# Optimization experiments

Measured on AMD Instinct MI355X. Metric: run time of the kernel, lower is better.

## Reference

```python
"""Hybrid bidirectional encoder trunk (DEPTH layers) applied to two request batches with shared weights.

Inputs:
  x_prompt (BATCH, SEQ, D_MODEL), x_sample (DEC_BATCH, DEC_SEQ, D_MODEL), plus per-layer stacked weights.
Outputs:
  (y_prompt (BATCH, SEQ, D_MODEL), y_sample (DEC_BATCH, DEC_SEQ, D_MODEL)).

Per layer (sandwich RMSNorm around every sub-layer):
  x += 0.5 * post(SwiGLU_1(pre(x)))                      # macaron half-step FFN
  x += post(Mix(pre(x)))                                 # parallel gated token mixers
  x += 0.5 * post(SwiGLU_2(pre(x)))                      # macaron half-step FFN
Mix(u): one combined input projection -> [A: GQA + qk-RMSNorm + 2-D axial rotary,
  B: 2-D neighbourhood attention with relative-position bias, C: bidirectional chunked GLA,
  per-branch sigmoid gates]; each branch projected to D_MODEL, gated sum, one output projection.
"""
import jax, jax.numpy as jnp
from jax import lax
import numpy as np

D_MODEL = 2048
BATCH = 16
SEQ = 2048
DEPTH = 4
DEC_BATCH = 8
DEC_SEQ = 2048

GRID_W = 64
HEAD_DIM = 128
A_Q = D_MODEL // 2
A_HEADS = A_Q // HEAD_DIM
A_KV_HEADS = A_HEADS // 4
A_GROUP = A_HEADS // A_KV_HEADS
A_KV = A_KV_HEADS * HEAD_DIM
ROPE_THETA = 10000.0
Q_BLOCK = 128
B_W = D_MODEL // 4
B_HEADS = B_W // HEAD_DIM
NA_ROWS = 8
NA_COLS = 16
C_V = D_MODEL // 4
C_HEADS = 4
C_DV = C_V // C_HEADS
C_DK = C_DV // 2
C_K = C_HEADS * C_DK
C_RANK = 16
C_TAU = 16.0
C_CHUNK = 64
D_FF = 5632
EPS = 1e-6
N_BRANCH = 3

SPLITS = (A_Q, A_KV, A_KV,
          B_W, B_W, B_W,
          C_K, C_K, C_V, C_V,
          C_RANK, C_RANK,
          D_MODEL, D_MODEL, D_MODEL)
N_IN = sum(SPLITS)
SPLIT_IDX = tuple(int(i) for i in np.cumsum(SPLITS)[:-1])


def rms_norm(x, gain):
    x32 = x.astype(jnp.float32)
    y = x32 * lax.rsqrt(jnp.mean(x32 * x32, axis=-1, keepdims=True) + EPS)
    return (y * gain.astype(jnp.float32)).astype(x.dtype)


def swiglu(x, w_in, w_out):
    g, u = jnp.split(x @ w_in, 2, axis=-1)
    return (jax.nn.silu(g) * u) @ w_out


def axial_rope(n_tok):
    t = jnp.arange(n_tok)
    pos_r = (t // GRID_W).astype(jnp.float32)
    pos_c = (t % GRID_W).astype(jnp.float32)
    half = HEAD_DIM // 2
    inv = ROPE_THETA ** (-jnp.arange(0, half, 2, dtype=jnp.float32) / half)
    ang = jnp.concatenate([pos_r[:, None] * inv, pos_c[:, None] * inv], axis=-1)
    return jnp.cos(ang), jnp.sin(ang)


def apply_rope(x, cos, sin):
    xp = x.astype(jnp.float32).reshape(*x.shape[:-1], HEAD_DIM // 2, 2)
    x1, x2 = xp[..., 0], xp[..., 1]
    c = cos[None, :, None, :]
    s = sin[None, :, None, :]
    out = jnp.stack([x1 * c - x2 * s, x1 * s + x2 * c], axis=-1)
    return out.reshape(x.shape).astype(x.dtype)


def mixer_a(q, k, v, qk_gain, cos, sin):
    bsz, n_tok, _ = q.shape
    q = q.reshape(bsz, n_tok, A_HEADS, HEAD_DIM)
    k = k.reshape(bsz, n_tok, A_KV_HEADS, HEAD_DIM)
    v = v.reshape(bsz, n_tok, A_KV_HEADS, HEAD_DIM)
    q = apply_rope(rms_norm(q, qk_gain[0]), cos, sin)
    k = apply_rope(rms_norm(k, qk_gain[1]), cos, sin)
    n_blk = n_tok // Q_BLOCK
    qb_all = q.reshape(bsz, n_blk, Q_BLOCK, A_KV_HEADS, A_GROUP, HEAD_DIM).transpose(1, 0, 2, 3, 4, 5)
    scale = HEAD_DIM ** -0.5

    def block(qb):
        s = jnp.einsum('bqkgd,bskd->bkgqs', qb, k, preferred_element_type=jnp.float32) * scale
        p = jax.nn.softmax(s, axis=-1).astype(v.dtype)
        return jnp.einsum('bkgqs,bskd->bqkgd', p, v)

    o = lax.map(block, qb_all)
    return o.transpose(1, 0, 2, 3, 4, 5).reshape(bsz, n_tok, A_Q)


def mixer_b(q, k, v, rpb):
    bsz, n_tok, _ = q.shape
    rows = n_tok // GRID_W
    wr = min(NA_ROWS, rows)
    q = q.reshape(bsz, rows, GRID_W, B_HEADS, HEAD_DIM) * (HEAD_DIM ** -0.5)
    k = k.reshape(bsz, rows, GRID_W, B_HEADS, HEAD_DIM)
    v = v.reshape(bsz, rows, GRID_W, B_HEADS, HEAD_DIM)
    cols = jnp.arange(GRID_W)
    col_start = jnp.clip(cols - NA_COLS // 2, 0, GRID_W - NA_COLS)
    col_idx = col_start[:, None] + jnp.arange(NA_COLS)[None, :]
    dc = col_idx - cols[:, None] + (NA_COLS - 1)

    def row_block(r):
        rs = jnp.clip(r - wr // 2, 0, rows - wr)
        kb = lax.dynamic_slice_in_dim(k, rs, wr, axis=1)
        vb = lax.dynamic_slice_in_dim(v, rs, wr, axis=1)
        kw = kb[:, :, col_idx]
        vw = vb[:, :, col_idx]
        dr = rs + jnp.arange(wr) - r + (NA_ROWS - 1)
        bias = rpb[:, dr[:, None, None], dc[None, :, :]]
        qr = lax.dynamic_index_in_dim(q, r, axis=1, keepdims=False)
        s = jnp.einsum('bqhd,bwqjhd->bhqwj', qr, kw, preferred_element_type=jnp.float32)
        s = s + bias.transpose(0, 2, 1, 3)[None].astype(jnp.float32)
        p = jax.nn.softmax(s.reshape(bsz, B_HEADS, GRID_W, wr * NA_COLS), axis=-1)
        p = p.reshape(bsz, B_HEADS, GRID_W, wr, NA_COLS).astype(v.dtype)
        return jnp.einsum('bhqwj,bwqjhd->bqhd', p, vw)

    o = lax.map(row_block, jnp.arange(rows))
    return o.transpose(1, 0, 2, 3, 4).reshape(bsz, n_tok, B_W)


def gla_scan(q, k, v, g):
    bsz, n_tok, n_h, dk = q.shape
    dv = v.shape[-1]
    n_ch = n_tok // C_CHUNK

    def to_chunks(t):
        return t.reshape(bsz, n_ch, C_CHUNK, n_h, t.shape[-1]).transpose(1, 0, 3, 2, 4)

    mask = jnp.tril(jnp.ones((C_CHUNK, C_CHUNK), dtype=bool))

    def step(state, inp):
        qi, ki, vi, gi = inp
        b = jnp.cumsum(gi, axis=-2)
        diff = b[:, :, :, None, :] - b[:, :, None, :, :]
        decay = jnp.exp(jnp.where(mask[:, :, None], diff, -jnp.inf))
        attn = jnp.einsum('bhid,bhjd,bhijd->bhij', qi, ki, decay)
        o = jnp.einsum('bhij,bhjv->bhiv', attn, vi) + jnp.einsum('bhid,bhdv->bhiv', qi * jnp.exp(b), state)
        b_last = b[:, :, -1:, :]
        state = jnp.exp(b_last[:, :, 0, :, None]) * state + jnp.einsum('bhjd,bhjv->bhdv', ki * jnp.exp(b_last - b), vi)
        return state, o

    state0 = jnp.zeros((bsz, n_h, dk, dv), jnp.float32)
    _, o = lax.scan(step, state0, (to_chunks(q), to_chunks(k), to_chunks(v), to_chunks(g)))
    return o.transpose(1, 0, 3, 2, 4).reshape(bsz, n_tok, n_h, dv)


def mixer_c(xq, xk, xv, xog, lr_f, lr_b, w_decay, b_decay, onorm):
    bsz, n_tok, _ = xq.shape
    f32 = jnp.float32
    q = xq.astype(f32).reshape(bsz, n_tok, C_HEADS, C_DK) * (C_DK ** -0.5)
    k = xk.astype(f32).reshape(bsz, n_tok, C_HEADS, C_DK)
    v = xv.astype(f32).reshape(bsz, n_tok, C_HEADS, C_DV)

    def log_decay(lr, w2, b2):
        z = lr.astype(f32) @ w2.astype(f32) + b2.astype(f32)
        return (jax.nn.log_sigmoid(z) / C_TAU).reshape(bsz, n_tok, C_HEADS, C_DK)

    g_f = log_decay(lr_f, w_decay[0], b_decay[0])
    g_b = log_decay(lr_b, w_decay[1], b_decay[1])
    flip = lambda t: jnp.flip(t, axis=1)
    o_f = gla_scan(q, k, v, g_f)
    o_b = flip(gla_scan(flip(q), flip(k), flip(v), flip(g_b)))
    o = rms_norm(o_f + o_b, onorm).reshape(bsz, n_tok, C_V)
    o = o * jax.nn.silu(xog.astype(f32))
    return o.astype(xq.dtype)


def token_mixing(u, w_in, gate_bias, qk_norm_a, rpb_b, w_decay_c, b_decay_c, onorm_c,
                 w_br_a, w_br_b, w_br_c, w_out, cos, sin):
    proj = u @ w_in
    (aq, ak, av, bq, bk, bv, cq, ck, cv, cog, clf, clb, ga, gb, gc) = jnp.split(proj, SPLIT_IDX, axis=-1)
    ya = mixer_a(aq, ak, av, qk_norm_a, cos, sin) @ w_br_a
    yb = mixer_b(bq, bk, bv, rpb_b) @ w_br_b
    yc = mixer_c(cq, ck, cv, cog, clf, clb, w_decay_c, b_decay_c, onorm_c) @ w_br_c
    merged = (jax.nn.sigmoid(ga + gate_bias[0]) * ya
              + jax.nn.sigmoid(gb + gate_bias[1]) * yb
              + jax.nn.sigmoid(gc + gate_bias[2]) * yc)
    return merged @ w_out


def trunk(x, norm_gains, w_in, gate_bias, qk_norm_a, rpb_b, w_decay_c, b_decay_c, onorm_c,
          w_br_a, w_br_b, w_br_c, w_out, w_ffn1_in, w_ffn1_out, w_ffn2_in, w_ffn2_out):
    cos, sin = axial_rope(x.shape[1])
    for l in range(DEPTH):
        ng = norm_gains[l]
        x = x + 0.5 * rms_norm(swiglu(rms_norm(x, ng[0]), w_ffn1_in[l], w_ffn1_out[l]), ng[1])
        mix = token_mixing(rms_norm(x, ng[2]), w_in[l], gate_bias[l], qk_norm_a[l], rpb_b[l],
                           w_decay_c[l], b_decay_c[l], onorm_c[l], w_br_a[l], w_br_b[l], w_br_c[l],
                           w_out[l], cos, sin)
        x = x + rms_norm(mix, ng[3])
        x = x + 0.5 * rms_norm(swiglu(rms_norm(x, ng[4]), w_ffn2_in[l], w_ffn2_out[l]), ng[5])
    return x


def setup_inputs(seed: int = 0) -> dict:
    key = jax.random.key(seed)
    ks = jax.random.split(key, 20)
    f32 = jnp.float32

    def dense(k, shape, fan_in):
        return jax.random.normal(k, shape, f32) * (fan_in ** -0.5)

    return {
        "x_prompt": jax.random.normal(ks[0], (BATCH, SEQ, D_MODEL), f32),
        "x_sample": jax.random.normal(ks[1], (DEC_BATCH, DEC_SEQ, D_MODEL), f32),
        "norm_gains": 1.0 + 0.02 * jax.random.normal(ks[2], (DEPTH, 6, D_MODEL), f32),
        "w_in": dense(ks[3], (DEPTH, D_MODEL, N_IN), D_MODEL),
        "gate_bias": 0.02 * jax.random.normal(ks[4], (DEPTH, N_BRANCH, D_MODEL), f32),
        "qk_norm_a": 1.0 + 0.02 * jax.random.normal(ks[5], (DEPTH, 2, HEAD_DIM), f32),
        "rpb_b": 0.1 * jax.random.normal(ks[6], (DEPTH, B_HEADS, 2 * NA_ROWS - 1, 2 * NA_COLS - 1), f32),
        "w_decay_c": dense(ks[7], (DEPTH, 2, C_RANK, C_K), C_RANK),
        "b_decay_c": 0.1 * jax.random.normal(ks[8], (DEPTH, 2, C_K), f32),
        "onorm_c": 1.0 + 0.02 * jax.random.normal(ks[9], (DEPTH, C_DV), f32),
        "w_br_a": dense(ks[10], (DEPTH, A_Q, D_MODEL), A_Q),
        "w_br_b": dense(ks[11], (DEPTH, B_W, D_MODEL), B_W),
        "w_br_c": dense(ks[12], (DEPTH, C_V, D_MODEL), C_V),
        "w_out": dense(ks[13], (DEPTH, D_MODEL, D_MODEL), D_MODEL),
        "w_ffn1_in": dense(ks[14], (DEPTH, D_MODEL, 2 * D_FF), D_MODEL),
        "w_ffn1_out": dense(ks[15], (DEPTH, D_FF, D_MODEL), D_FF),
        "w_ffn2_in": dense(ks[16], (DEPTH, D_MODEL, 2 * D_FF), D_MODEL),
        "w_ffn2_out": dense(ks[17], (DEPTH, D_FF, D_MODEL), D_FF),
    }


def reference(x_prompt, x_sample, norm_gains, w_in, gate_bias, qk_norm_a, rpb_b, w_decay_c, b_decay_c,
              onorm_c, w_br_a, w_br_b, w_br_c, w_out, w_ffn1_in, w_ffn1_out, w_ffn2_in, w_ffn2_out):
    y_prompt = trunk(x_prompt, norm_gains, w_in, gate_bias, qk_norm_a, rpb_b, w_decay_c, b_decay_c, onorm_c,
                     w_br_a, w_br_b, w_br_c, w_out, w_ffn1_in, w_ffn1_out, w_ffn2_in, w_ffn2_out)
    y_sample = trunk(x_sample, norm_gains, w_in, gate_bias, qk_norm_a, rpb_b, w_decay_c, b_decay_c, onorm_c,
                     w_br_a, w_br_b, w_br_c, w_out, w_ffn1_in, w_ffn1_out, w_ffn2_in, w_ffn2_out)
    return (y_prompt, y_sample)
```

## Files before the change

### kernel.hip

```cpp
#include <hip/hip_runtime.h>
#include <cstdio>
#include <cstdint>
__device__ __forceinline__ void wg_sync() { __builtin_amdgcn_fence(__ATOMIC_RELEASE, "workgroup"); __builtin_amdgcn_s_barrier(); __builtin_amdgcn_fence(__ATOMIC_ACQUIRE, "workgroup"); }
#define __syncthreads() wg_sync()

#ifndef ONE_LAUNCH
#define ONE_LAUNCH 1
#endif
#ifndef WGM_FI
#define WGM_FI 4
#endif
#ifndef WGM_FO
#define WGM_FO 2
#endif
#ifndef WGM_M1
#define WGM_M1 4
#endif
#ifndef WGM_M45
#define WGM_M45 4
#endif
#ifndef ATT_DUP
#define ATT_DUP 0
#endif
#ifndef DUP_MASK
// ... 39 lines not shown
constexpr size_t WS_BIG = 385 * MiB;
constexpr size_t WS_PROJ = WS_BIG;
constexpr size_t WS_GATES = WS_BIG + 432 * MiB;
constexpr size_t WS_LR = WS_BIG + 1008 * MiB;
constexpr size_t WS_H = WS_BIG;
constexpr size_t WS_Y = WS_BIG + 528 * MiB;
constexpr size_t WS_OFB = WS_BIG + 1014 * MiB;
constexpr size_t WS_MG = WS_OFB + 48 * MiB;
constexpr size_t WS_RSTD = WS_MG + 192 * MiB;
constexpr size_t WS_OA = WS_RSTD + 1 * MiB;
constexpr int LDOM = 2048, OM_B = 1024, OM_C = 1536;
constexpr size_t WS_END = WS_OA + 192 * MiB;
constexpr int CW_Q = 32768;
static_assert(WS_Y + (size_t)M * D * 4 <= WS_LR, "Y inside GATES region");
constexpr int CW_BAR = 4096;
constexpr int CW_KRDY = 49152;
constexpr size_t ROPE_OFF = 524288;

__device__ __forceinline__ unsigned cvt_pk_bf16(float lo, float hi) { unsigned r; asm volatile("v_cvt_pk_bf16_f32 %0, %1, %2" : "=v"(r) : "v"(lo), "v"(hi)); return r; }
__device__ __forceinline__ float bflo(unsigned w) { return __uint_as_float(w << 16); }
__device__ __forceinline__ float bfhi(unsigned w) { return __uint_as_float(w & 0xffff0000u); }
__device__ __forceinline__ float bf2f(bf16_t v) { return __uint_as_float(((unsigned)v) << 16); }
__device__ __forceinline__ bf16_t f2bf(float f) { unsigned u = __float_as_uint(f); return (bf16_t)((u + 0x7fffu + ((u >> 16) & 1u)) >> 16); }
__device__ __forceinline__ float wave_sum(float v) {
#pragma unroll
    for (int o = 1; o < 64; o <<= 1) v += __shfl_xor(v, o);
    return v;
}
__device__ __forceinline__ float wave_max(float v) {
#pragma unroll
    for (int o = 1; o < 64; o <<= 1) v = fmaxf(v, __shfl_xor(v, o));
    return v;
}
__device__ __forceinline__ int opaque_tid() { int t = threadIdx.x; asm volatile("" : "+v"(t)); return t; }
__device__ __forceinline__ unsigned char* opq(unsigned char* p) { asm volatile("" : "+s"(p)); return p; }
__device__ __forceinline__ const float* lds_ptr(volatile LAS unsigned long long* tab, int i) { const unsigned long long v = tab[i];
    const unsigned lo = __builtin_amdgcn_readfirstlane((unsigned)v), hi = __builtin_amdgcn_readfirstlane((unsigned)(v >> 32)); return (const float*)(((unsigned long long)hi << 32) | lo); }
#define LDS_WAIT() asm volatile("s_waitcnt lgkmcnt(0)" ::: "memory")
#define VM_WAIT() asm volatile("s_waitcnt vmcnt(0)" ::: "memory")

namespace pg8 {
constexpr int BM = 256, BK = 64, HALF = 128, HTB = HALF * BK * 2, STAGE_BYTES = 8 * HTB, NXCD = 8;
__host__ __device__ __forceinline__ int lds_byte(int r, int c) { const int st = (r >> 4) * 2 + (c >> 5), rr = r & 15, cc = c & 31, ob = rr * 64 + cc * 2; return st * 1024 + (ob ^ (((ob >> 9) & 1) << 5)); }
__host__ __device__ __forceinline__ void stage_rc(int b, int& R, int& C) { const int st = b / 1024, sb = b % 1024, swz = sb ^ (((sb >> 9) & 1) << 5); R = (st >> 1) * 16 + swz / 64; C = (st & 1) * 32 + (swz % 64) / 2; }
__host__ __device__ __forceinline__ int perm32(int rho) { const int n = rho >> 4, i = rho & 15; return 8 * (i >> 2) + 4 * n + (i & 3); }

struct Unit { int pm, pn; };
struct Gemm { const bf16_t* A; const bf16_t* Bt; int M, N, K, lda; };

struct StaticOrder {
// ... 548 lines not shown
    constexpr int I_BA = (D / 32) * (1024 / 64);
    constexpr int I_BB = (D / 32) * (512 / 64);
    constexpr int I_WO = (D / 32) * (D / 64);
    constexpr int NITEMS = I_IN + 2 * I_FI + 2 * I_FO + I_BA + 2 * I_BB + I_WO;
    for (int it = gw; it < NITEMS; it += NGW) {
        int r = it;
        if (r < I_IN) { const int nb = r % (NIN_PAD / 32), kb = r / (NIN_PAD / 32); const int d0 = nb * 32;
            const int src = d0 < 4608 ? d0 : (d0 < 10752 ? d0 + 32 : (d0 < 10784 ? 4608 + (d0 - 10752) : -1));
            transpose_item(w.w_in, NIN, D, kb * 64, src, (bf16_t*)(ws + WS_WIN), d0, scr, lane, w.ng + 2 * D); continue; } r -= I_IN;
        if (r < 2 * I_FI) { const int which = r / I_FI; r -= which * I_FI; const int nb = r % (2 * FF / 32), kb = r / (2 * FF / 32); const int d0 = nb * 32;
            const int t = d0 >> 8, within = d0 & 255; const int src = within < 128 ? 128 * t + within : FF + 128 * t + (within - 128);
            transpose_item(which ? w.f2i : w.f1i, 2 * FF, D, kb * 64, src, (bf16_t*)(ws + (which ? WS_WF2I : WS_WF1I)), d0, scr, lane, w.ng + (which ? 4 * D : 0)); continue; } r -= 2 * I_FI;
        if (r < 2 * I_FO) { const int which = r / I_FO; r -= which * I_FO; const int nb = r % (D / 32), kb = r / (D / 32);
            transpose_item(which ? w.f2o : w.f1o, D, FF, kb * 64, nb * 32, (bf16_t*)(ws + (which ? WS_WF2O : WS_WF1O)), nb * 32, scr, lane); continue; } r -= 2 * I_FO;
        if (r < I_BA) { const int nb = r % (D / 32), kb = r / (D / 32);
            transpose_item(w.w_bra, D, 1024, kb * 64, nb * 32, (bf16_t*)(ws + WS_WBRA), nb * 32, scr, lane, nullptr, LDOM); continue; } r -= I_BA;
        if (r < 2 * I_BB) { const int which = r / I_BB; r -= which * I_BB; const int nb = r % (D / 32), kb = r / (D / 32);
            transpose_item(which ? w.w_brc : w.w_brb, D, 512, kb * 64, nb * 32, (bf16_t*)(ws + WS_WBRA) + (which ? OM_C : OM_B), nb * 32, scr, lane, nullptr, LDOM); continue; } r -= 2 * I_BB;
        { const int nb = r % (D / 32), kb = r / (D / 32);
            transpose_item(w.w_out, D, D, kb * 64, nb * 32, (bf16_t*)(ws + WS_WOUT), nb * 32, scr, lane); }
    }
}
__device__ __forceinline__ void phase_norm(bf16_t* XB, const bf16_t* Y, float* RSTD, float* OUT, const float* gpost, float coef, int gw, int NGW, int lane) {
    for (int m = gw; m < M; m += NGW) {
        const u32x2* xr = (const u32x2*)(XB + (size_t)m * D) + lane; const u32x2* yr = (const u32x2*)(Y + (size_t)m * D) + lane;
        f32x4 x[8], y[8]; float s = 0.f;
#pragma unroll
        for (int j = 0; j < 8; ++j) { const u32x2 t = yr[64 * j], q = xr[64 * j]; y[j] = (f32x4){bflo(t.x), bfhi(t.x), bflo(t.y), bfhi(t.y)}; x[j] = (f32x4){bflo(q.x), bfhi(q.x), bflo(q.y), bfhi(q.y)};
            s += (y[j].x * y[j].x + y[j].y * y[j].y) + (y[j].z * y[j].z + y[j].w * y[j].w); }
        const float rstd = coef * (1.0f / sqrtf(wave_sum(s) * (1.0f / D) + EPS));
        float s2 = 0.f;
#pragma unroll
        for (int j = 0; j < 8; ++j) { const f32x4 g = ((const f32x4*)gpost)[lane + 64 * j]; x[j] = x[j] + y[j] * g * rstd; s2 += (x[j].x * x[j].x + x[j].y * x[j].y) + (x[j].z * x[j].z + x[j].w * x[j].w); }
        if (OUT) { f32x4* xo = (f32x4*)(OUT + (size_t)m * D) + lane;
#pragma unroll
            for (int j = 0; j < 8; ++j) xo[64 * j] = x[j];
        } else {
            u32x2* o8 = (u32x2*)(XB + (size_t)m * D) + lane;
#pragma unroll
            for (int j = 0; j < 8; ++j) { u32x2 w; w.x = cvt_pk_bf16(x[j].x, x[j].y); w.y = cvt_pk_bf16(x[j].z, x[j].w); o8[64 * j] = w; }
            const float r2 = 1.0f / sqrtf(wave_sum(s2) * (1.0f / D) + EPS);
            if (lane == 0) RSTD[m] = r2;
        }
    }
}
__device__ __forceinline__ void prep_k(bf16_t* PROJ, const float* qk_gain  , const f32x2* cs  , int gw, int NGW, int lane) {
    const float gk0 = qk_gain[128 + 2 * lane], gk1 = qk_gain[128 + 2 * lane + 1];
    for (int m0 = gw; m0 < M; m0 += 4 * NGW) {
        unsigned v[4][2]; f32x2 c_s[4];
#pragma unroll
        for (int i = 0; i < 4; ++i) { const int m = m0 + i * NGW; if (m < M) { const int t = m & (SEQ - 1), pr = t >> 6, pc = t & 63;
            const unsigned* row = (const unsigned*)(PROJ + (size_t)m * NPROJ + C_AK); v[i][0] = row[lane]; v[i][1] = row[64 + lane]; c_s[i] = cs[((lane < 32) ? pr : pc) * 32 + (lane & 31)]; } }
#pragma unroll
        for (int i = 0; i < 4; ++i) { const int m = m0 + i * NGW; if (m < M) { unsigned* row = (unsigned*)(PROJ + (size_t)m * NPROJ + C_AK);
#pragma unroll
            for (int h = 0; h < 2; ++h) { const float x1 = bflo(v[i][h]), x2 = bfhi(v[i][h]);
                const float rstd = 1.0f / sqrtf(wave_sum(x1 * x1 + x2 * x2) * (1.0f / 128.0f) + EPS);
                const float n1 = x1 * rstd * gk0, n2 = x2 * rstd * gk1;
                row[h * 64 + lane] = cvt_pk_bf16(n1 * c_s[i].x - n2 * c_s[i].y, n1 * c_s[i].y + n2 * c_s[i].x); } } }
    }
}
__device__ __forceinline__ void tr_pair(unsigned base, int pitch, int row0, int col0, int lane, s16x4& lo, s16x4& hi) {
    const int g = lane >> 4, i = lane & 15;
    const unsigned addr = base + (unsigned)((row0 + 4 * g + (i >> 2)) * pitch + (col0 + 4 * (i & 3)) * 2);
    asm volatile("ds_read_b64_tr_b16 %0, %1" : "=&v"(lo) : "v"(addr) : "memory");
    asm volatile("ds_read_b64_tr_b16 %0, %1" : "=&v"(hi) : "v"(addr + (unsigned)(16 * pitch)) : "memory");
}
#define TR_JOIN(L, H) ((bf16x8){L[0], L[1], L[2], L[3], H[0], H[1], H[2], H[3]})
__device__ __forceinline__ bf16x8 pack8(const float* x) { u32x4 w; w.x = cvt_pk_bf16(x[0], x[1]); w.y = cvt_pk_bf16(x[2], x[3]); w.z = cvt_pk_bf16(x[4], x[5]); w.w = cvt_pk_bf16(x[6], x[7]); return *reinterpret_cast<bf16x8*>(&w); }
__device__ __forceinline__ void na_unit(const bf16_t* PROJ, bf16_t* OB  , LAS unsigned char* lds, int u) {
    const int tid = opaque_tid(), lane = tid & 63, w = __builtin_amdgcn_readfirstlane(tid >> 6);
    constexpr int PV = 272, O_V = 0, O_RPB = 2 * 64 * PV;
    LAS float* rpbs = (LAS float*)(lds + O_RPB);
    const unsigned lbase = (unsigned)(uintptr_t)lds;
    const int ib = w & 3, vh = w >> 2;
    {
        int lane_o = lane; asm volatile("" : "+v"(lane_o));
        const int g = lane_o >> 4, li = lane_o & 15;
        const int r = u & 31, h = (u >> 5) & 3, b = u >> 7;
        const int rs = min(max(r - 4, 0), 24);
        const int c = 16 * ib + li, cs0 = min(max(c - 8, 0), 48);
        const size_t tq = (size_t)b * SEQ + r * 64 + c;
        bf16x8 qf[4];
#pragma unroll
        for (int ks = 0; ks < 4; ++ks) qf[ks] = *(const bf16x8*)(PROJ + tq * NPROJ + C_BQ + h * 128 + 32 * ks + 8 * g);
        int jbv[4], dcv[4];
#pragma unroll
        for (int rr = 0; rr < 4; ++rr) { const int km = 4 * g + rr; jbv[rr] = (cs0 + 15 - km) >> 4; dcv[rr] = 16 * jbv[rr] + km - c + 15; }
        f32x4 o[4];
#pragma unroll
        for (int vt = 0; vt < 4; ++vt) o[vt] = (f32x4){0.f, 0.f, 0.f, 0.f};
        float m_run = -1e30f, l_run = 0.f;
        const int sr = tid >> 4, sc = (tid & 15) * 8;
        const int jlo = ib > 1 ? ib - 1 : 0, jhi = ib < 2 ? ib + 1 : 3;
        bf16x8 kf[4][4], vr0, vr1;
#define NA_LOADK(kr_) do { const size_t kt_ = (size_t)b * SEQ + (size_t)(rs + (kr_)) * 64; \
            _Pragma("unroll") for (int jb = 0; jb < 4; ++jb) if (jb >= jlo && jb <= jhi) { const bf16_t* kp = PROJ + (kt_ + 16 * jb + li) * NPROJ + C_BK + h * 128 + 8 * g; \
                _Pragma("unroll") for (int ks = 0; ks < 4; ++ks) kf[jb][ks] = *(const bf16x8*)(kp + 32 * ks); } } while (0)
#define NA_LOADV(kr_) do { const size_t kt_ = (size_t)b * SEQ + (size_t)(rs + (kr_)) * 64; \
            vr0 = *(const bf16x8*)(PROJ + (kt_ + sr) * NPROJ + C_BV + h * 128 + sc); vr1 = *(const bf16x8*)(PROJ + (kt_ + sr + 32) * NPROJ + C_BV + h * 128 + sc); } while (0)
        NA_LOADV(0); NA_LOADK(0);
        for (int kr = 0; kr < 8; ++kr) {
            *(LAS bf16x8*)(lds + O_V + (kr & 1) * 64 * PV + sr * PV + sc * 2) = vr0; *(LAS bf16x8*)(lds + O_V + (kr & 1) * 64 * PV + (sr + 32) * PV + sc * 2) = vr1;
            if (kr + 1 < 8) NA_LOADV(kr + 1);
            f32x4 s[4];
#pragma unroll
            for (int jb = 0; jb < 4; ++jb) { s[jb] = (f32x4){0.f, 0.f, 0.f, 0.f};
                if (jb >= jlo && jb <= jhi) {
#pragma unroll
                    for (int ks = 0; ks < 4; ++ks) s[jb] = __builtin_amdgcn_mfma_f32_16x16x32_bf16(kf[jb][ks], qf[ks], s[jb], 0, 0, 0); } }
            if (kr + 1 < 8) NA_LOADK(kr + 1);
            const int dr = rs + kr - r + 7;
            float mx = -1e30f;
#pragma unroll
            for (int rr = 0; rr < 4; ++rr) { const float bias = rpbs[(h * 15 + dr) * 31 + dcv[rr]];
#pragma unroll
                for (int jb = 0; jb < 4; ++jb) { const float v = (jb == jbv[rr]) ? s[jb][rr] * 0.088388347648318440f + bias : -1e30f; s[jb][rr] = v; mx = fmaxf(mx, v); } }
            mx = fmaxf(mx, __shfl_xor(mx, 16)); mx = fmaxf(mx, __shfl_xor(mx, 32));
            const float m_new = fmaxf(m_run, mx), alpha = __expf(m_run - m_new);
            m_run = m_new;
            float ps = 0.f;
#pragma unroll
            for (int jb = 0; jb < 4; ++jb)
#pragma unroll
                for (int rr = 0; rr < 4; ++rr) { const float p = (jb == jbv[rr]) ? __expf(s[jb][rr] - m_new) : 0.f; s[jb][rr] = p; ps += p; }
            l_run = l_run * alpha + ps;
            bf16x8 pfr[2];
#pragma unroll
            for (int ss = 0; ss < 2; ++ss) { const float t[8] = {s[2 * ss][0], s[2 * ss][1], s[2 * ss][2], s[2 * ss][3], s[2 * ss + 1][0], s[2 * ss + 1][1], s[2 * ss + 1][2], s[2 * ss + 1][3]}; pfr[ss] = pack8(t); }
            __syncthreads();
            s16x4 vl[4][2], vhh[4][2];
            {
                const unsigned vbase = lbase + O_V + (unsigned)((kr & 1) * 64 * PV + (4 * g + (li >> 2)) * PV + (64 * vh + 4 * (li & 3)) * 2);
                asm volatile("ds_read_b64_tr_b16 %0, %16 offset:0\n\t"
                         "ds_read_b64_tr_b16 %1, %16 offset:4352\n\t"
                         "ds_read_b64_tr_b16 %2, %16 offset:8704\n\t"
                         "ds_read_b64_tr_b16 %3, %16 offset:13056\n\t"
                         "ds_read_b64_tr_b16 %4, %16 offset:32\n\t"
                         "ds_read_b64_tr_b16 %5, %16 offset:4384\n\t"
                         "ds_read_b64_tr_b16 %6, %16 offset:8736\n\t"
                         "ds_read_b64_tr_b16 %7, %16 offset:13088\n\t"
                         "ds_read_b64_tr_b16 %8, %16 offset:64\n\t"
                         "ds_read_b64_tr_b16 %9, %16 offset:4416\n\t"
                         "ds_read_b64_tr_b16 %10, %16 offset:8768\n\t"
                         "ds_read_b64_tr_b16 %11, %16 offset:13120\n\t"
                         "ds_read_b64_tr_b16 %12, %16 offset:96\n\t"
                         "ds_read_b64_tr_b16 %13, %16 offset:4448\n\t"
                         "ds_read_b64_tr_b16 %14, %16 offset:8800\n\t"
                         "ds_read_b64_tr_b16 %15, %16 offset:13152\n\t"
                         "s_waitcnt lgkmcnt(0)"
                         : "=&v"(vl[0][0]), "=&v"(vhh[0][0]), "=&v"(vl[0][1]), "=&v"(vhh[0][1]), "=&v"(vl[1][0]), "=&v"(vhh[1][0]), "=&v"(vl[1][1]), "=&v"(vhh[1][1]), "=&v"(vl[2][0]), "=&v"(vhh[2][0]), "=&v"(vl[2][1]), "=&v"(vhh[2][1]), "=&v"(vl[3][0]), "=&v"(vhh[3][0]), "=&v"(vl[3][1]), "=&v"(vhh[3][1])
                         : "v"(vbase) : "memory");
            }
            __builtin_amdgcn_sched_barrier(0);
#pragma unroll
            for (int vt = 0; vt < 4; ++vt) { o[vt] = o[vt] * alpha;
#pragma unroll
                for (int ss = 0; ss < 2; ++ss) o[vt] = __builtin_amdgcn_mfma_f32_16x16x32_bf16(TR_JOIN(vl[vt][ss], vhh[vt][ss]), pfr[ss], o[vt], 0, 0, 0); }
        }
#undef NA_LOADK
#undef NA_LOADV
        l_run += __shfl_xor(l_run, 16); l_run += __shfl_xor(l_run, 32);
        const float inv = 1.0f / l_run;
#pragma unroll
        for (int vt = 0; vt < 4; ++vt) { u32x2 ov; ov.x = cvt_pk_bf16(o[vt].x * inv, o[vt].y * inv); ov.y = cvt_pk_bf16(o[vt].z * inv, o[vt].w * inv);
            *(u32x2*)(OB + tq * LDOM + h * 128 + 64 * vh + 16 * vt + 4 * g) = ov; }
        __syncthreads();
    }
}
__device__ __forceinline__ void na_load_bias(const float* rpb, LAS unsigned char* lds) {
    const int tid = opaque_tid(); LAS float* rpbs = (LAS float*)(lds + 2 * 64 * 272);
    __syncthreads();
    for (int i = tid; i < 4 * 15 * 31; i += 512) rpbs[i] = rpb[i];
    __syncthreads();
}
__device__ __forceinline__ float logsig16(float z) { return (fminf(z, 0.f) - __logf(1.0f + __expf(-fabsf(z)))) * (1.0f / 16.0f); }
__device__ __forceinline__ void gla_seq_unit(const bf16_t* PROJ, const float* LR, const float* w_decay  , const float* b_decay  , bf16_t* OFB, bf16_t* OC, const float* onorm,
                                             LAS unsigned char* lds, int b, int h) {
    const int tid = opaque_tid(), lane = tid & 63, w = __builtin_amdgcn_readfirstlane(tid >> 6);
    constexpr int P64 = 144, PV = 272;
    constexpr int O_Q = 0, O_K = 9216, O_KH = 18432, O_V = 27648, O_S = 45056, O_DEC = 63488, O_W2 = 63744;
    const unsigned lbase = (unsigned)(uintptr_t)lds;
    const int ib = w & 3, vh = w >> 2, g = lane >> 4, li = lane & 15;
    LAS float* w2s = (LAS float*)(lds + O_W2);
    LAS float* gns = (LAS float*)(lds + 68608);
    __syncthreads(); if (tid < 128) gns[tid] = onorm[tid];
    LAS float* red = (LAS float*)(lds + 68096);
  for (int dir = 0; dir < 2; ++dir) {
    __syncthreads();
// ... 217 lines not shown
        if (IN(P_M1)) { PENV;
            unsigned char* ws = WSP();
            pg8::Gemm g{(const bf16_t*)(ws + WS_XN), (const bf16_t*)(ws + WS_WIN), M, NIN_PAD, D, D}; pg8::StaticOrder S; S.init(M, NIN_PAD, G, wg, WGM_M1);
            pg8::EpiProj E{(bf16_t*)(ws + WS_PROJ), (u32x4*)(ws + WS_GATES), (float*)(ws + WS_LR), INP(4) + (size_t)l * 3 * D, (const float*)(ws + WS_RSTD)};
            pg8::gemm_phase<pg8::EpiProj, pg8::StaticOrder, true, true>(lds, g, S, E);
            if ((DUP_MASK >> P_M1) & 1u) pg8::gemm_phase<pg8::EpiProj, pg8::StaticOrder, true, true>(lds, g, S, E);
            SEAM(gp0 + P_M1);
        }
        if (IN(P_ATT)) { PENV;
            unsigned char* ws = WSP(); bf16_t* PROJ = (bf16_t*)(ws + WS_PROJ);
            {
                const int tid_k = opaque_tid(), lane_k = tid_k & 63, gw_k = wg * 8 + __builtin_amdgcn_readfirstlane(tid_k >> 6);
                prep_k(PROJ, INP(5) + (size_t)l * 256, (const f32x2*)(ws + WS_CTL + ROPE_OFF), gw_k, G * 8, lane_k);
                asm volatile("s_waitcnt vmcnt(0)" ::: "memory"); __syncthreads();
                if (threadIdx.x == 0) { __builtin_amdgcn_fence(__ATOMIC_RELEASE, "agent"); asm volatile("s_waitcnt vmcnt(0)" ::: "memory");
                    __hip_atomic_fetch_add((unsigned*)(ws + WS_CTL) + CW_KRDY + 64 * l, 1u, __ATOMIC_RELAXED, __HIP_MEMORY_SCOPE_AGENT); }
            }
            bool k_ready = false;
            const int ngrp = (G % 8 == 0) ? 8 : 1, xg = wg % ngrp, slot = wg / ngrp, per = G / ngrp;
            for (int gu = slot; gu < 96 / ngrp; gu += per) { const int U = xg * (96 / ngrp) + gu;
                gla_seq_unit(PROJ, (const float*)(ws + WS_LR), INP(7) + (size_t)l * 2 * 16 * 256, INP(8) + (size_t)l * 512, (bf16_t*)(ws + WS_OFB), (bf16_t*)(ws + WS_OA) + OM_C, INP(9) + (size_t)l * 128, lds, U >> 2, U & 3); }
            na_load_bias(INP(6) + (size_t)l * 4 * 15 * 31, lds);
            unsigned* head = (unsigned*)(ws + WS_CTL) + CW_Q + (l * 8 + xg) * 64;
            const int n_att = 1536 / ngrp, n_na = 3072 / ngrp;
            LAS unsigned* qslot = (LAS unsigned*)(lds + MISC_OFF + 64);
            for (;;) {
                __syncthreads();
                if (threadIdx.x == 0) *qslot = __hip_atomic_fetch_add(head, 1u, __ATOMIC_RELAXED, __HIP_MEMORY_SCOPE_AGENT);
                __syncthreads();
                const int idx = __builtin_amdgcn_readfirstlane((int)*(volatile LAS unsigned*)qslot);
                if (idx >= n_att * (1 + ATT_DUP) + n_na) break;
                if (idx < n_att * (1 + ATT_DUP)) { const int idx0 = idx; const int idx = idx0 % n_att;
                    const int rnd = idx >> 5, mem = idx & 31, grp = (ngrp == 8) ? rnd * 8 + xg : rnd;
                    const int b = grp >> 1, kvh = grp & 1, h = kvh * 4 + (mem >> 3), qb = mem & 7;
                    const size_t rowq = (size_t)b * SEQ + qb * 256, rowk = (size_t)b * SEQ;
                    bf16_t* Qp = PROJ + rowq * NPROJ + C_AQ + h * 128;
                    if (!k_ready) {
                        if (threadIdx.x == 0) { unsigned* kc = (unsigned*)(ws + WS_CTL) + CW_KRDY + 64 * l; unsigned sp = 0u;
                            while (__hip_atomic_load(kc, __ATOMIC_RELAXED, __HIP_MEMORY_SCOPE_AGENT) < (unsigned)G && ++sp < XB_SPIN_CAP) __builtin_amdgcn_s_sleep(1);
                            __builtin_amdgcn_fence(__ATOMIC_ACQUIRE, "agent"); asm volatile("s_waitcnt vmcnt(0)" ::: "memory"); }
                        __syncthreads(); k_ready = true; }
                    att::attn_dense_body(Qp, PROJ + rowk * NPROJ + C_AK + kvh * 128, PROJ + rowk * NPROJ + C_AV + kvh * 128, (bf16_t*)(ws + WS_OA) + rowq * LDOM + h * 128, SEQ, (char*)lds_raw + 49152, INP(5) + (size_t)l * 256, (const f32x2*)(ws + WS_CTL + ROPE_OFF), qb * 256);
                } else {
                    na_unit(PROJ, (bf16_t*)(ws + WS_OA) + OM_B, lds, xg * n_na + (idx - n_att * (1 + ATT_DUP)));
                }
            }
            SEAM(gp0 + P_GLA);
// ... 57 lines not shown
```

Baseline: 34.67 ms.

## Batch four query rows per neighbourhood-attention unit, pipeline norm loads, DPP wave sum

The neighbourhood-attention unit now processes four query rows per work item, with each wave handling two rows. This lets the K/V rows loaded into registers and LDS be reused across overlapping neighbourhood windows, so fewer units are dispatched and redundant K/V loads are cut. The residual-norm phase is restructured to double-buffer the loads of the next row while processing the current one, using wider 16-byte accesses with the gain hoisted. wave_sum switches from shuffle-xor to DPP plus readlane. The trade-offs are higher register pressure and per-row activity checks that waste some MFMA slots at the edges.

Measured after the change: 34.18 ms. About the same (-1.4%).

```diff
diff --git a/kernel.hip b/kernel.hip
--- a/kernel.hip
+++ b/kernel.hip
@@ -85,10 +85,11 @@
 __device__ __forceinline__ float bfhi(unsigned w) { return __uint_as_float(w & 0xffff0000u); }
 __device__ __forceinline__ float bf2f(bf16_t v) { return __uint_as_float(((unsigned)v) << 16); }
 __device__ __forceinline__ bf16_t f2bf(float f) { unsigned u = __float_as_uint(f); return (bf16_t)((u + 0x7fffu + ((u >> 16) & 1u)) >> 16); }
+template <int CTRL> __device__ __forceinline__ float dpp_f(float v) { return __int_as_float(__builtin_amdgcn_update_dpp(0, __float_as_int(v), CTRL, 0xF, 0xF, true)); }
 __device__ __forceinline__ float wave_sum(float v) {
-#pragma unroll
-    for (int o = 1; o < 64; o <<= 1) v += __shfl_xor(v, o);
-    return v;
+    v += dpp_f<0xB1>(v); v += dpp_f<0x4E>(v); v += dpp_f<0x141>(v); v += dpp_f<0x140>(v);
+    const int b = __float_as_int(v);
+    return (__int_as_float(__builtin_amdgcn_readlane(b, 0)) + __int_as_float(__builtin_amdgcn_readlane(b, 16))) + (__int_as_float(__builtin_amdgcn_readlane(b, 32)) + __int_as_float(__builtin_amdgcn_readlane(b, 48)));
 }
 __device__ __forceinline__ float wave_max(float v) {
 #pragma unroll
@@ -683,27 +684,38 @@
     }
 }
 __device__ __forceinline__ void phase_norm(bf16_t* XB, const bf16_t* Y, float* RSTD, float* OUT, const float* gpost, float coef, int gw, int NGW, int lane) {
-    for (int m = gw; m < M; m += NGW) {
-        const u32x2* xr = (const u32x2*)(XB + (size_t)m * D) + lane; const u32x2* yr = (const u32x2*)(Y + (size_t)m * D) + lane;
-        f32x4 x[8], y[8]; float s = 0.f;
-#pragma unroll
-        for (int j = 0; j < 8; ++j) { const u32x2 t = yr[64 * j], q = xr[64 * j]; y[j] = (f32x4){bflo(t.x), bfhi(t.x), bflo(t.y), bfhi(t.y)}; x[j] = (f32x4){bflo(q.x), bfhi(q.x), bflo(q.y), bfhi(q.y)};
-            s += (y[j].x * y[j].x + y[j].y * y[j].y) + (y[j].z * y[j].z + y[j].w * y[j].w); }
-        const float rstd = coef * (1.0f / sqrtf(wave_sum(s) * (1.0f / D) + EPS));
-        float s2 = 0.f;
-#pragma unroll
-        for (int j = 0; j < 8; ++j) { const f32x4 g = ((const f32x4*)gpost)[lane + 64 * j]; x[j] = x[j] + y[j] * g * rstd; s2 += (x[j].x * x[j].x + x[j].y * x[j].y) + (x[j].z * x[j].z + x[j].w * x[j].w); }
-        if (OUT) { f32x4* xo = (f32x4*)(OUT + (size_t)m * D) + lane;
-#pragma unroll
-            for (int j = 0; j < 8; ++j) xo[64 * j] = x[j];
-        } else {
-            u32x2* o8 = (u32x2*)(XB + (size_t)m * D) + lane;
-#pragma unroll
-            for (int j = 0; j < 8; ++j) { u32x2 w; w.x = cvt_pk_bf16(x[j].x, x[j].y); w.y = cvt_pk_bf16(x[j].z, x[j].w); o8[64 * j] = w; }
-            const float r2 = 1.0f / sqrtf(wave_sum(s2) * (1.0f / D) + EPS);
-            if (lane == 0) RSTD[m] = r2;
-        }
-    }
+    f32x4 g[8];
+#pragma unroll
+    for (int j = 0; j < 4; ++j) { g[2 * j] = *(const f32x4*)(gpost + 512 * j + 8 * lane); g[2 * j + 1] = *(const f32x4*)(gpost + 512 * j + 8 * lane + 4); }
+#define NRM_LOAD(X, Yq, m_) do { const u32x4* xr_ = (const u32x4*)(XB + (size_t)(m_) * D) + lane; const u32x4* yr_ = (const u32x4*)(Y + (size_t)(m_) * D) + lane; \
+        _Pragma("unroll") for (int j = 0; j < 4; ++j) { Yq[j] = yr_[64 * j]; X[j] = xr_[64 * j]; } } while (0)
+#define NRM_UNP(q_, lo, hi) do { lo = (f32x4){bflo((q_).x), bfhi((q_).x), bflo((q_).y), bfhi((q_).y)}; hi = (f32x4){bflo((q_).z), bfhi((q_).z), bflo((q_).w), bfhi((q_).w)}; } while (0)
+#define NRM_PROC(X, Yq, m_) do { f32x4 x[8], y[8]; float s = 0.f; \
+        _Pragma("unroll") for (int j = 0; j < 4; ++j) { NRM_UNP(Yq[j], y[2 * j], y[2 * j + 1]); NRM_UNP(X[j], x[2 * j], x[2 * j + 1]); } \
+        _Pragma("unroll") for (int j = 0; j < 8; ++j) s += (y[j].x * y[j].x + y[j].y * y[j].y) + (y[j].z * y[j].z + y[j].w * y[j].w); \
+        const float rstd = coef * (1.0f / sqrtf(wave_sum(s) * (1.0f / D) + EPS)); float s2 = 0.f; \
+        _Pragma("unroll") for (int j = 0; j < 8; ++j) { x[j] = x[j] + y[j] * g[j] * rstd; s2 += (x[j].x * x[j].x + x[j].y * x[j].y) + (x[j].z * x[j].z + x[j].w * x[j].w); } \
+        if (OUT) { f32x4* xo = (f32x4*)(OUT + (size_t)(m_) * D + 8 * lane); \
+            _Pragma("unroll") for (int j = 0; j < 4; ++j) { xo[128 * j] = x[2 * j]; xo[128 * j + 1] = x[2 * j + 1]; } \
+        } else { u32x4* o16 = (u32x4*)(XB + (size_t)(m_) * D) + lane; \
+            _Pragma("unroll") for (int j = 0; j < 4; ++j) { u32x4 w; w.x = cvt_pk_bf16(x[2 * j].x, x[2 * j].y); w.y = cvt_pk_bf16(x[2 * j].z, x[2 * j].w); w.z = cvt_pk_bf16(x[2 * j + 1].x, x[2 * j + 1].y); w.w = cvt_pk_bf16(x[2 * j + 1].z, x[2 * j + 1].w); o16[64 * j] = w; } \
+            const float r2 = 1.0f / sqrtf(wave_sum(s2) * (1.0f / D) + EPS); if (lane == 0) RSTD[m_] = r2; } } while (0)
+    u32x4 xa[4], ya[4], xb[4], yb[4];
+    int m = gw;
+    if (m < M) NRM_LOAD(xa, ya, m);
+    while (m < M) {
+        const int mb = m + NGW, mbl = mb < M ? mb : m;
+        NRM_LOAD(xb, yb, mbl);
+        NRM_PROC(xa, ya, m);
+        if (mb >= M) break;
+        const int ma = mb + NGW, mal = ma < M ? ma : mb;
+        NRM_LOAD(xa, ya, mal);
+        NRM_PROC(xb, yb, mb);
+        m = ma;
+    }
+#undef NRM_LOAD
+#undef NRM_UNP
+#undef NRM_PROC
 }
 __device__ __forceinline__ void prep_k(bf16_t* PROJ, const float* qk_gain  , const f32x2* cs  , int gw, int NGW, int lane) {
     const float gk0 = qk_gain[128 + 2 * lane], gk1 = qk_gain[128 + 2 * lane + 1];
@@ -729,103 +741,132 @@
 }
 #define TR_JOIN(L, H) ((bf16x8){L[0], L[1], L[2], L[3], H[0], H[1], H[2], H[3]})
 __device__ __forceinline__ bf16x8 pack8(const float* x) { u32x4 w; w.x = cvt_pk_bf16(x[0], x[1]); w.y = cvt_pk_bf16(x[2], x[3]); w.z = cvt_pk_bf16(x[4], x[5]); w.w = cvt_pk_bf16(x[6], x[7]); return *reinterpret_cast<bf16x8*>(&w); }
+constexpr int NAR = 4;
 __device__ __forceinline__ void na_unit(const bf16_t* PROJ, bf16_t* OB  , LAS unsigned char* lds, int u) {
     const int tid = opaque_tid(), lane = tid & 63, w = __builtin_amdgcn_readfirstlane(tid >> 6);
     constexpr int PV = 272, O_V = 0, O_RPB = 2 * 64 * PV;
     LAS float* rpbs = (LAS float*)(lds + O_RPB);
     const unsigned lbase = (unsigned)(uintptr_t)lds;
-    const int ib = w & 3, vh = w >> 2;
+    const int ib = w & 3, qh = w >> 2;
     {
         int lane_o = lane; asm volatile("" : "+v"(lane_o));
         const int g = lane_o >> 4, li = lane_o & 15;
-        const int r = u & 31, h = (u >> 5) & 3, b = u >> 7;
-        const int rs = min(max(r - 4, 0), 24);
+        const int r0 = (u & 7) * NAR, h = (u >> 3) & 3, b = u >> 5;
+        const int klo = min(max(r0 - 4, 0), 24), khi = min(max(r0 + NAR - 1 - 4, 0), 24) + 7, nk = khi - klo + 1;
         const int c = 16 * ib + li, cs0 = min(max(c - 8, 0), 48);
-        const size_t tq = (size_t)b * SEQ + r * 64 + c;
-        bf16x8 qf[4];
-#pragma unroll
-        for (int ks = 0; ks < 4; ++ks) qf[ks] = *(const bf16x8*)(PROJ + tq * NPROJ + C_BQ + h * 128 + 32 * ks + 8 * g);
+        const int rw = r0 + 2 * qh;
+        const size_t tq = (size_t)b * SEQ + rw * 64 + c;
+        bf16x8 qf[2][4];
+#pragma unroll
+        for (int q = 0; q < 2; ++q)
+#pragma unroll
+            for (int ks = 0; ks < 4; ++ks) qf[q][ks] = *(const bf16x8*)(PROJ + (tq + 64 * q) * NPROJ + C_BQ + h * 128 + 32 * ks + 8 * g);
         int jbv[4], dcv[4];
 #pragma unroll
         for (int rr = 0; rr < 4; ++rr) { const int km = 4 * g + rr; jbv[rr] = (cs0 + 15 - km) >> 4; dcv[rr] = 16 * jbv[rr] + km - c + 15; }
-        f32x4 o[4];
-#pragma unroll
-        for (int vt = 0; vt < 4; ++vt) o[vt] = (f32x4){0.f, 0.f, 0.f, 0.f};
-        float m_run = -1e30f, l_run = 0.f;
+        f32x4 o[2][8]; float m_run[2], l_run[2];
+#pragma unroll
+        for (int q = 0; q < 2; ++q) { m_run[q] = -1e30f; l_run[q] = 0.f;
+#pragma unroll
+            for (int vt = 0; vt < 8; ++vt) o[q][vt] = (f32x4){0.f, 0.f, 0.f, 0.f}; }
         const int sr = tid >> 4, sc = (tid & 15) * 8;
-        const int jlo = ib > 1 ? ib - 1 : 0, jhi = ib < 2 ? ib + 1 : 3;
-        bf16x8 kf[4][4], vr0, vr1;
-#define NA_LOADK(kr_) do { const size_t kt_ = (size_t)b * SEQ + (size_t)(rs + (kr_)) * 64; \
-            _Pragma("unroll") for (int jb = 0; jb < 4; ++jb) if (jb >= jlo && jb <= jhi) { const bf16_t* kp = PROJ + (kt_ + 16 * jb + li) * NPROJ + C_BK + h * 128 + 8 * g; \
-                _Pragma("unroll") for (int ks = 0; ks < 4; ++ks) kf[jb][ks] = *(const bf16x8*)(kp + 32 * ks); } } while (0)
-#define NA_LOADV(kr_) do { const size_t kt_ = (size_t)b * SEQ + (size_t)(rs + (kr_)) * 64; \
+        const int jlo = ib > 1 ? ib - 1 : 0, jn = (ib == 0 || ib == 3) ? 2 : 3;
+        bf16x8 kf[3][4], vr0, vr1;
+#define NA_LOADK(kr_) do { const size_t kt_ = (size_t)b * SEQ + (size_t)(klo + (kr_)) * 64; \
+            _Pragma("unroll") for (int jj = 0; jj < 3; ++jj) if (jj < jn) { const bf16_t* kp = PROJ + (kt_ + 16 * (jlo + jj) + li) * NPROJ + C_BK + h * 128 + 8 * g; \
+                _Pragma("unroll") for (int ks = 0; ks < 4; ++ks) kf[jj][ks] = *(const bf16x8*)(kp + 32 * ks); } } while (0)
+#define NA_LOADV(kr_) do { const size_t kt_ = (size_t)b * SEQ + (size_t)(klo + (kr_)) * 64; \
             vr0 = *(const bf16x8*)(PROJ + (kt_ + sr) * NPROJ + C_BV + h * 128 + sc); vr1 = *(const bf16x8*)(PROJ + (kt_ + sr + 32) * NPROJ + C_BV + h * 128 + sc); } while (0)
         NA_LOADV(0); NA_LOADK(0);
-        for (int kr = 0; kr < 8; ++kr) {
+        for (int kr = 0; kr < nk; ++kr) {
+            const int kabs = klo + kr;
             *(LAS bf16x8*)(lds + O_V + (kr & 1) * 64 * PV + sr * PV + sc * 2) = vr0; *(LAS bf16x8*)(lds + O_V + (kr & 1) * 64 * PV + (sr + 32) * PV + sc * 2) = vr1;
-            if (kr + 1 < 8) NA_LOADV(kr + 1);
-            f32x4 s[4];
-#pragma unroll
-            for (int jb = 0; jb < 4; ++jb) { s[jb] = (f32x4){0.f, 0.f, 0.f, 0.f};
-                if (jb >= jlo && jb <= jhi) {
-#pragma unroll
-                    for (int ks = 0; ks < 4; ++ks) s[jb] = __builtin_amdgcn_mfma_f32_16x16x32_bf16(kf[jb][ks], qf[ks], s[jb], 0, 0, 0); } }
-            if (kr + 1 < 8) NA_LOADK(kr + 1);
-            const int dr = rs + kr - r + 7;
-            float mx = -1e30f;
-#pragma unroll
-            for (int rr = 0; rr < 4; ++rr) { const float bias = rpbs[(h * 15 + dr) * 31 + dcv[rr]];
-#pragma unroll
-                for (int jb = 0; jb < 4; ++jb) { const float v = (jb == jbv[rr]) ? s[jb][rr] * 0.088388347648318440f + bias : -1e30f; s[jb][rr] = v; mx = fmaxf(mx, v); } }
-            mx = fmaxf(mx, __shfl_xor(mx, 16)); mx = fmaxf(mx, __shfl_xor(mx, 32));
-            const float m_new = fmaxf(m_run, mx), alpha = __expf(m_run - m_new);
-            m_run = m_new;
-            float ps = 0.f;
-#pragma unroll
-            for (int jb = 0; jb < 4; ++jb)
-#pragma unroll
-                for (int rr = 0; rr < 4; ++rr) { const float p = (jb == jbv[rr]) ? __expf(s[jb][rr] - m_new) : 0.f; s[jb][rr] = p; ps += p; }
-            l_run = l_run * alpha + ps;
-            bf16x8 pfr[2];
-#pragma unroll
-            for (int ss = 0; ss < 2; ++ss) { const float t[8] = {s[2 * ss][0], s[2 * ss][1], s[2 * ss][2], s[2 * ss][3], s[2 * ss + 1][0], s[2 * ss + 1][1], s[2 * ss + 1][2], s[2 * ss + 1][3]}; pfr[ss] = pack8(t); }
+            if (kr + 1 < nk) NA_LOADV(kr + 1);
+            bf16x8 pfr[2][2]; float alpha[2]; bool act[2];
+#pragma unroll
+            for (int q = 0; q < 2; ++q) {
+                const int rq = rw + q, rsq = min(max(rq - 4, 0), 24);
+                act[q] = (kabs >= rsq) && (kabs <= rsq + 7);
+                alpha[q] = 1.0f;
+                if (act[q]) {
+                    f32x4 s[3];
+#pragma unroll
+                    for (int jj = 0; jj < 3; ++jj) { s[jj] = (f32x4){0.f, 0.f, 0.f, 0.f};
+                        if (jj < jn) {
+#pragma unroll
+                            for (int ks = 0; ks < 4; ++ks) s[jj] = __builtin_amdgcn_mfma_f32_16x16x32_bf16(kf[jj][ks], qf[q][ks], s[jj], 0, 0, 0); } }
+                    const int dr = kabs - rq + 7;
+                    float mx = -1e30f;
+#pragma unroll
+                    for (int rr = 0; rr < 4; ++rr) { const float bias = rpbs[(h * 15 + dr) * 31 + dcv[rr]];
+#pragma unroll
+                        for (int jj = 0; jj < 3; ++jj) { const float v = (jlo + jj == jbv[rr]) ? s[jj][rr] * 0.088388347648318440f + bias : -1e30f; s[jj][rr] = v; mx = fmaxf(mx, v); } }
+                    mx = fmaxf(mx, __shfl_xor(mx, 16)); mx = fmaxf(mx, __shfl_xor(mx, 32));
+                    const float m_new = fmaxf(m_run[q], mx); alpha[q] = __expf(m_run[q] - m_new);
+                    m_run[q] = m_new;
+                    float ps = 0.f;
+#pragma unroll
+                    for (int jj = 0; jj < 3; ++jj)
+#pragma unroll
+                        for (int rr = 0; rr < 4; ++rr) { const float p = (jlo + jj == jbv[rr]) ? __expf(s[jj][rr] - m_new) : 0.f; s[jj][rr] = p; ps += p; }
+                    l_run[q] = l_run[q] * alpha[q] + ps;
+                    float t[16];
+#pragma unroll
+                    for (int jb = 0; jb < 4; ++jb)
+#pragma unroll
+                        for (int rr = 0; rr < 4; ++rr) { float v = 0.f;
+#pragma unroll
+                            for (int jj = 0; jj < 3; ++jj) v = (jlo + jj == jb) ? s[jj][rr] : v;
+                            t[4 * jb + rr] = v; }
+                    pfr[q][0] = pack8(t); pfr[q][1] = pack8(t + 8);
+                } else { pfr[q][0] = pfr[q][1] = (bf16x8){0, 0, 0, 0, 0, 0, 0, 0}; }
+            }
+            if (kr + 1 < nk) NA_LOADK(kr + 1);
             __syncthreads();
-            s16x4 vl[4][2], vhh[4][2];
-            {
-                const unsigned vbase = lbase + O_V + (unsigned)((kr & 1) * 64 * PV + (4 * g + (li >> 2)) * PV + (64 * vh + 4 * (li & 3)) * 2);
-                asm volatile("ds_read_b64_tr_b16 %0, %16 offset:0\n\t"
-                         "ds_read_b64_tr_b16 %1, %16 offset:4352\n\t"
-                         "ds_read_b64_tr_b16 %2, %16 offset:8704\n\t"
-                         "ds_read_b64_tr_b16 %3, %16 offset:13056\n\t"
-                         "ds_read_b64_tr_b16 %4, %16 offset:32\n\t"
-                         "ds_read_b64_tr_b16 %5, %16 offset:4384\n\t"
-                         "ds_read_b64_tr_b16 %6, %16 offset:8736\n\t"
-                         "ds_read_b64_tr_b16 %7, %16 offset:13088\n\t"
-                         "ds_read_b64_tr_b16 %8, %16 offset:64\n\t"
-                         "ds_read_b64_tr_b16 %9, %16 offset:4416\n\t"
-                         "ds_read_b64_tr_b16 %10, %16 offset:8768\n\t"
-                         "ds_read_b64_tr_b16 %11, %16 offset:13120\n\t"
-                         "ds_read_b64_tr_b16 %12, %16 offset:96\n\t"
-                         "ds_read_b64_tr_b16 %13, %16 offset:4448\n\t"
-                         "ds_read_b64_tr_b16 %14, %16 offset:8800\n\t"
-                         "ds_read_b64_tr_b16 %15, %16 offset:13152\n\t"
-                         "s_waitcnt lgkmcnt(0)"
-                         : "=&v"(vl[0][0]), "=&v"(vhh[0][0]), "=&v"(vl[0][1]), "=&v"(vhh[0][1]), "=&v"(vl[1][0]), "=&v"(vhh[1][0]), "=&v"(vl[1][1]), "=&v"(vhh[1][1]), "=&v"(vl[2][0]), "=&v"(vhh[2][0]), "=&v"(vl[2][1]), "=&v"(vhh[2][1]), "=&v"(vl[3][0]), "=&v"(vhh[3][0]), "=&v"(vl[3][1]), "=&v"(vhh[3][1])
-                         : "v"(vbase) : "memory");
+#pragma unroll
+            for (int vh = 0; vh < 2; ++vh) {
+                s16x4 vl[4][2], vhh[4][2];
+                {
+                    const unsigned vbase = lbase + O_V + (unsigned)((kr & 1) * 64 * PV + (4 * g + (li >> 2)) * PV + (64 * vh + 4 * (li & 3)) * 2);
+                    asm volatile("ds_read_b64_tr_b16 %0, %16 offset:0\n\t"
+                             "ds_read_b64_tr_b16 %1, %16 offset:4352\n\t"
+                             "ds_read_b64_tr_b16 %2, %16 offset:8704\n\t"
+                             "ds_read_b64_tr_b16 %3, %16 offset:13056\n\t"
+                             "ds_read_b64_tr_b16 %4, %16 offset:32\n\t"
+                             "ds_read_b64_tr_b16 %5, %16 offset:4384\n\t"
+                             "ds_read_b64_tr_b16 %6, %16 offset:8736\n\t"
+                             "ds_read_b64_tr_b16 %7, %16 offset:13088\n\t"
+                             "ds_read_b64_tr_b16 %8, %16 offset:64\n\t"
+                             "ds_read_b64_tr_b16 %9, %16 offset:4416\n\t"
+                             "ds_read_b64_tr_b16 %10, %16 offset:8768\n\t"
+                             "ds_read_b64_tr_b16 %11, %16 offset:13120\n\t"
+                             "ds_read_b64_tr_b16 %12, %16 offset:96\n\t"
+                             "ds_read_b64_tr_b16 %13, %16 offset:4448\n\t"
+                             "ds_read_b64_tr_b16 %14, %16 offset:8800\n\t"
+                             "ds_read_b64_tr_b16 %15, %16 offset:13152\n\t"
+                             "s_waitcnt lgkmcnt(0)"
+                             : "=&v"(vl[0][0]), "=&v"(vhh[0][0]), "=&v"(vl[0][1]), "=&v"(vhh[0][1]), "=&v"(vl[1][0]), "=&v"(vhh[1][0]), "=&v"(vl[1][1]), "=&v"(vhh[1][1]), "=&v"(vl[2][0]), "=&v"(vhh[2][0]), "=&v"(vl[2][1]), "=&v"(vhh[2][1]), "=&v"(vl[3][0]), "=&v"(vhh[3][0]), "=&v"(vl[3][1]), "=&v"(vhh[3][1])
+                             : "v"(vbase) : "memory");
+                }
+                __builtin_amdgcn_sched_barrier(0);
+#pragma unroll
+                for (int q = 0; q < 2; ++q) if (act[q]) {
+#pragma unroll
+                    for (int vt = 0; vt < 4; ++vt) { f32x4 acc = o[q][4 * vh + vt] * alpha[q];
+#pragma unroll
+                        for (int ss = 0; ss < 2; ++ss) acc = __builtin_amdgcn_mfma_f32_16x16x32_bf16(TR_JOIN(vl[vt][ss], vhh[vt][ss]), pfr[q][ss], acc, 0, 0, 0);
+                        o[q][4 * vh + vt] = acc; } }
             }
-            __builtin_amdgcn_sched_barrier(0);
-#pragma unroll
-            for (int vt = 0; vt < 4; ++vt) { o[vt] = o[vt] * alpha;
-#pragma unroll
-                for (int ss = 0; ss < 2; ++ss) o[vt] = __builtin_amdgcn_mfma_f32_16x16x32_bf16(TR_JOIN(vl[vt][ss], vhh[vt][ss]), pfr[ss], o[vt], 0, 0, 0); }
         }
 #undef NA_LOADK
 #undef NA_LOADV
-        l_run += __shfl_xor(l_run, 16); l_run += __shfl_xor(l_run, 32);
-        const float inv = 1.0f / l_run;
-#pragma unroll
-        for (int vt = 0; vt < 4; ++vt) { u32x2 ov; ov.x = cvt_pk_bf16(o[vt].x * inv, o[vt].y * inv); ov.y = cvt_pk_bf16(o[vt].z * inv, o[vt].w * inv);
-            *(u32x2*)(OB + tq * LDOM + h * 128 + 64 * vh + 16 * vt + 4 * g) = ov; }
+#pragma unroll
+        for (int q = 0; q < 2; ++q) {
+            float lr = l_run[q]; lr += __shfl_xor(lr, 16); lr += __shfl_xor(lr, 32);
+            const float inv = 1.0f / lr;
+#pragma unroll
+            for (int vt = 0; vt < 8; ++vt) { u32x2 ov; ov.x = cvt_pk_bf16(o[q][vt].x * inv, o[q][vt].y * inv); ov.y = cvt_pk_bf16(o[q][vt].z * inv, o[q][vt].w * inv);
+                *(u32x2*)(OB + (tq + 64 * q) * LDOM + h * 128 + 16 * vt + 4 * g) = ov; } }
         __syncthreads();
     }
 }
@@ -1089,7 +1130,7 @@
                 gla_seq_unit(PROJ, (const float*)(ws + WS_LR), INP(7) + (size_t)l * 2 * 16 * 256, INP(8) + (size_t)l * 512, (bf16_t*)(ws + WS_OFB), (bf16_t*)(ws + WS_OA) + OM_C, INP(9) + (size_t)l * 128, lds, U >> 2, U & 3); }
             na_load_bias(INP(6) + (size_t)l * 4 * 15 * 31, lds);
             unsigned* head = (unsigned*)(ws + WS_CTL) + CW_Q + (l * 8 + xg) * 64;
-            const int n_att = 1536 / ngrp, n_na = 3072 / ngrp;
+            const int n_att = 1536 / ngrp, n_na = (3072 / NAR) / ngrp;
             LAS unsigned* qslot = (LAS unsigned*)(lds + MISC_OFF + 64);
             for (;;) {
                 __syncthreads();
```
